# Optimization experiments

Measured on AMD Instinct MI355X. Metric: run time of the kernel, lower is better.

## Reference

```python
import math
import jax, jax.numpy as jnp
from jax import lax

D_MODEL = 2048
BATCH = 4
SEQ = 2048
DEPTH = 1
DEC_BATCH = 128
DEC_SEQ = 8

ML_HEADS = 4
ML_DK = 256
ML_DV = 512
ML_QK = ML_HEADS * ML_DK
ML_V = ML_HEADS * ML_DV
HG_HEADS = 8
HG_DK = 128
HG_DV = 256
HG_K = HG_HEADS * HG_DK
HG_V = HG_HEADS * HG_DV
D_FF = 4 * D_MODEL
CHUNK = 64
LN_EPS = 1e-5
DEEPNORM_ALPHA = (2.0 * DEPTH) ** 0.25
DEEPNORM_BETA = (8.0 * DEPTH) ** -0.25
SPLITS = (ML_QK, ML_QK, ML_V, ML_HEADS, ML_HEADS, ML_V, HG_K, HG_K, HG_V, HG_V, D_MODEL, D_MODEL)
D_IN = sum(SPLITS)


def _layernorm(x, g, b):
    xf = x.astype(jnp.float32)
    mu = jnp.mean(xf, axis=-1, keepdims=True)
    var = jnp.mean(jnp.square(xf - mu), axis=-1, keepdims=True)
    return ((xf - mu) * lax.rsqrt(var + LN_EPS) * g.astype(jnp.float32) + b.astype(jnp.float32)).astype(x.dtype)


def _split_chunks(a, nc, L):
    a = a.reshape(a.shape[:2] + (nc, L) + a.shape[3:])
    return jnp.moveaxis(a, 2, 0)


def _merge_chunks(h):
    h = jnp.moveaxis(h, 0, 2)
    return h.reshape(h.shape[:2] + (h.shape[2] * h.shape[3],) + h.shape[4:])


def _mlstm(q, k, v, ig, lf, C0, n0, m0):
    T = q.shape[2]
    L = math.gcd(T, CHUNK)
    nc = T // L
    causal = jnp.tril(jnp.ones((L, L), dtype=bool))

    def step(carry, xs):
        C, n, m = carry
        qc, kc, vc, igc, lfc = xs
        b = jnp.cumsum(lfc, axis=-1)
        logd = b[..., :, None] - b[..., None, :] + igc[..., None, :]
        logd = jnp.where(causal, logd, -jnp.inf)
        inter = b + m[..., None]
        m_t = jnp.maximum(inter, jnp.max(logd, axis=-1))
        d = jnp.exp(logd - m_t[..., None])
        w_inter = jnp.exp(inter - m_t)
        s = jnp.einsum('bhtk,bhsk->bhts', qc, kc) * d
        num = jnp.einsum('bhts,bhsv->bhtv', s, vc) + w_inter[..., None] * jnp.einsum('bhtk,bhkv->bhtv', qc, C)
        den = jnp.sum(s, axis=-1) + w_inter * jnp.einsum('bhtk,bhk->bht', qc, n)
        h = num / jnp.maximum(jnp.abs(den), jnp.exp(-m_t))[..., None]
        m_new = m_t[..., -1]
        w_end = jnp.exp(b[..., -1:] - b + igc - m_new[..., None])
        decay = jnp.exp(b[..., -1] + m - m_new)
        C_new = decay[..., None, None] * C + jnp.einsum('bhs,bhsk,bhsv->bhkv', w_end, kc, vc)
        n_new = decay[..., None] * n + jnp.einsum('bhs,bhsk->bhk', w_end, kc)
        return (C_new, n_new, m_new), h

    xs = (_split_chunks(q, nc, L), _split_chunks(k, nc, L), _split_chunks(v, nc, L),
          _split_chunks(ig, nc, L), _split_chunks(lf, nc, L))
    (C, n, m), h = lax.scan(step, (C0, n0, m0), xs)
    return _merge_chunks(h), C, n, m


def _hgrn2(q, lf, kin, i, S0):
    T = q.shape[2]
    L = math.gcd(T, CHUNK)
    nc = T // L
    causal = jnp.tril(jnp.ones((L, L), dtype=bool))

    def step(S, xs):
        qc, lfc, kc, ic = xs
        G = jnp.cumsum(lfc, axis=2)
        rel = G[:, :, :, None, :] - G[:, :, None, :, :]
        rel = jnp.where(causal[:, :, None], rel, -jnp.inf)
        a = jnp.sum(qc[:, :, :, None, :] * jnp.exp(rel) * kc[:, :, None, :, :], axis=-1)
        o = jnp.einsum('bhts,bhsv->bhtv', a, ic) + jnp.einsum('bhtk,bhkv->bhtv', qc * jnp.exp(G), S)
        G_end = G[:, :, -1]
        S_new = jnp.exp(G_end)[..., None] * S + jnp.einsum('bhsk,bhsv->bhkv', kc * jnp.exp(G_end[:, :, None] - G), ic)
        return S_new, o

    xs = (_split_chunks(q, nc, L), _split_chunks(lf, nc, L), _split_chunks(kin, nc, L), _split_chunks(i, nc, L))
    S, o = lax.scan(step, S0, xs)
    return _merge_chunks(o), S


def _heads(a, n_heads):
    B, T, _ = a.shape
    return a.reshape(B, T, n_heads, -1).transpose(0, 2, 1, 3).astype(jnp.float32)


def _unheads(h):
    B, H, T, D = h.shape
    return h.transpose(0, 2, 1, 3).reshape(B, T, H * D)


def _layer(x, C0, n0, m0, S0, lb, w_in, b_ig, b_fg, ml_norm_g, hg_norm_g,
           w_branch_a, w_branch_b, w_out, ln1_g, ln1_b, w_up, w_down, ln2_g, ln2_b):
    f32 = jnp.float32
    offs = []
    acc = 0
    for s in SPLITS[:-1]:
        acc += s
        offs.append(acc)
    proj = jnp.einsum('btd,de->bte', x, w_in)
    (ml_q, ml_k, ml_v, ml_i, ml_f, ml_o, hg_q, hg_f, hg_i, hg_g, gate_a, gate_b) = jnp.split(proj, offs, axis=-1)

    q = _heads(ml_q, ML_HEADS)
    k = _heads(ml_k, ML_HEADS) * (ML_DK ** -0.5)
    v = _heads(ml_v, ML_HEADS)
    ig = (ml_i.astype(f32) + b_ig.astype(f32)).transpose(0, 2, 1)
    lf = jax.nn.log_sigmoid(ml_f.astype(f32) + b_fg.astype(f32)).transpose(0, 2, 1)
    h, C, n, m = _mlstm(q, k, v, ig, lf, C0.astype(f32), n0.astype(f32), m0.astype(f32))
    mu = jnp.mean(h, axis=-1, keepdims=True)
    var = jnp.mean(jnp.square(h - mu), axis=-1, keepdims=True)
    h = _unheads((h - mu) * lax.rsqrt(var + LN_EPS)) * ml_norm_g.astype(f32)
    branch_a = (h * jax.nn.sigmoid(ml_o.astype(f32))).astype(x.dtype)

    hq = _heads(hg_q, HG_HEADS)
    lbh = lb.reshape(HG_HEADS, 1, HG_DK)
    f = lbh + (1.0 - lbh) * jax.nn.sigmoid(_heads(hg_f, HG_HEADS))
    o, S = _hgrn2(hq, jnp.log(f), 1.0 - f, _heads(hg_i, HG_HEADS), S0.astype(f32))
    o = o * lax.rsqrt(jnp.mean(jnp.square(o), axis=-1, keepdims=True) + LN_EPS)
    o = _unheads(o) * hg_norm_g.astype(f32)
    branch_b = (o * jax.nn.silu(hg_g.astype(f32))).astype(x.dtype)

    ya = jnp.einsum('btv,vd->btd', branch_a, w_branch_a)
    yb = jnp.einsum('btv,vd->btd', branch_b, w_branch_b)
    merged = jax.nn.sigmoid(gate_a) * ya + jax.nn.sigmoid(gate_b) * yb
    mix = jnp.einsum('btd,de->bte', merged, w_out)
    x1 = _layernorm(DEEPNORM_ALPHA * x + mix, ln1_g, ln1_b)

    hid = jnp.square(jax.nn.relu(jnp.einsum('btd,df->btf', x1, w_up)))
    ff = jnp.einsum('btf,fd->btd', hid, w_down)
    y = _layernorm(DEEPNORM_ALPHA * x1 + ff, ln2_g, ln2_b)
    dt = x.dtype
    return y, C.astype(dt), n.astype(dt), m.astype(dt), S.astype(dt)


def setup_inputs(seed: int = 0) -> dict:
    key = jax.random.key(seed)
    ks = jax.random.split(key, 24)
    f32 = jnp.float32

    def nrm(k, shape, s):
        return jax.random.normal(k, shape, f32) * s

    return {
        "x_prompt": nrm(ks[0], (BATCH, SEQ, D_MODEL), 1.0),
        "x_sample": nrm(ks[1], (DEC_BATCH, DEC_SEQ, D_MODEL), 1.0),
        "state_mlstm_C": nrm(ks[2], (DEPTH, DEC_BATCH, ML_HEADS, ML_DK, ML_DV), 1.0),
        "state_mlstm_n": nrm(ks[3], (DEPTH, DEC_BATCH, ML_HEADS, ML_DK), 1.0),
        "state_mlstm_m": jax.random.uniform(ks[4], (DEPTH, DEC_BATCH, ML_HEADS), f32, 0.0, 3.0),
        "state_hgrn_S": nrm(ks[5], (DEPTH, DEC_BATCH, HG_HEADS, HG_DK, HG_DV), 1.0),
        "hg_lb_logits": nrm(ks[6], (DEPTH + 1, HG_K), 0.1),
        "w_in": nrm(ks[7], (DEPTH, D_MODEL, D_IN), D_MODEL ** -0.5),
        "b_ig": nrm(ks[8], (DEPTH, ML_HEADS), 0.1),
        "b_fg": jnp.linspace(3.0, 6.0, ML_HEADS, dtype=f32)[None, :] + nrm(ks[9], (DEPTH, ML_HEADS), 0.1),
        "ml_norm_g": 1.0 + nrm(ks[10], (DEPTH, ML_V), 0.05),
        "hg_norm_g": 1.0 + nrm(ks[11], (DEPTH, HG_V), 0.05),
        "w_branch_a": nrm(ks[12], (DEPTH, ML_V, D_MODEL), ML_V ** -0.5),
        "w_branch_b": nrm(ks[13], (DEPTH, HG_V, D_MODEL), HG_V ** -0.5),
        "w_out": nrm(ks[14], (DEPTH, D_MODEL, D_MODEL), DEEPNORM_BETA * D_MODEL ** -0.5),
        "ln1_g": 1.0 + nrm(ks[15], (DEPTH, D_MODEL), 0.05),
        "ln1_b": nrm(ks[16], (DEPTH, D_MODEL), 0.02),
        "w_up": nrm(ks[17], (DEPTH, D_MODEL, D_FF), D_MODEL ** -0.5),
        "w_down": nrm(ks[18], (DEPTH, D_FF, D_MODEL), DEEPNORM_BETA * D_FF ** -0.5),
        "ln2_g": 1.0 + nrm(ks[19], (DEPTH, D_MODEL), 0.05),
        "ln2_b": nrm(ks[20], (DEPTH, D_MODEL), 0.02),
    }


def reference(x_prompt, x_sample, state_mlstm_C, state_mlstm_n, state_mlstm_m, state_hgrn_S,
              hg_lb_logits, w_in, b_ig, b_fg, ml_norm_g, hg_norm_g, w_branch_a, w_branch_b, w_out,
              ln1_g, ln1_b, w_up, w_down, ln2_g, ln2_b):
    dt = x_prompt.dtype
    lb_all = jnp.cumsum(jax.nn.softmax(hg_lb_logits.astype(jnp.float32), axis=0), axis=0)
    xp, xs = x_prompt, x_sample
    Cp_l, np_l, mp_l, Sp_l = [], [], [], []
    Cs_l, ns_l, ms_l, Ss_l = [], [], [], []
    for l in range(DEPTH):
        params = (lb_all[l], w_in[l], b_ig[l], b_fg[l], ml_norm_g[l], hg_norm_g[l],
                  w_branch_a[l], w_branch_b[l], w_out[l], ln1_g[l], ln1_b[l], w_up[l], w_down[l], ln2_g[l], ln2_b[l])
        C0 = jnp.zeros((BATCH, ML_HEADS, ML_DK, ML_DV), dt)
        n0 = jnp.zeros((BATCH, ML_HEADS, ML_DK), dt)
        m0 = jnp.zeros((BATCH, ML_HEADS), dt)
        S0 = jnp.zeros((BATCH, HG_HEADS, HG_DK, HG_DV), dt)
        xp, Cp, n_p, mp, Sp = _layer(xp, C0, n0, m0, S0, *params)
        xs, Cs, n_s, ms, Ss = _layer(xs, state_mlstm_C[l], state_mlstm_n[l], state_mlstm_m[l], state_hgrn_S[l], *params)
        Cp_l.append(Cp); np_l.append(n_p); mp_l.append(mp); Sp_l.append(Sp)
        Cs_l.append(Cs); ns_l.append(n_s); ms_l.append(ms); Ss_l.append(Ss)
    return (xp, xs,
            jnp.stack(Cp_l), jnp.stack(np_l), jnp.stack(mp_l), jnp.stack(Sp_l),
            jnp.stack(Cs_l), jnp.stack(ns_l), jnp.stack(ms_l), jnp.stack(Ss_l))
```

## Files before the change

### kernel.hip

```cpp
#include <hip/hip_runtime.h>
#include <hip/hip_cooperative_groups.h>
#include <cstdio>
#include <cstdint>
namespace cg = cooperative_groups;

#define LAS __attribute__((address_space(3)))
typedef unsigned short bf16_t;
typedef short bf16x8 __attribute__((ext_vector_type(8)));
typedef short bf16x4 __attribute__((ext_vector_type(4)));
typedef float f32x4 __attribute__((ext_vector_type(4)));
typedef float f32x2 __attribute__((ext_vector_type(2)));
typedef unsigned u32x4 __attribute__((ext_vector_type(4)));
typedef unsigned u32x2 __attribute__((ext_vector_type(2)));

constexpr int D = 2048, NTP = 8192, NTS = 1024, NT = 9216, DIN = 16392, NP = 16384, DFF = 8192;
constexpr int C_MLQ = 0, C_MLK = 1024, C_MLV = 2048, C_MLO = 4096, C_HGQ = 6144, C_HGF = 7168, C_HGI = 8192, C_HGG = 10240, C_GA = 12288, C_GB = 14336;
constexpr float LN_EPS = 1e-5f;
constexpr float ALPHA = 1.189207115002721f;
constexpr size_t O_Y = 0, O_CP = 18874368, O_NP = 20971520, O_MP = 20975616, O_SP = 20975632, O_CS = 22024208, O_NS = 89133072, O_MS = 89264144, O_SS = 89264656;
constexpr size_t WS_CTL = 0;
constexpr size_t WS_BAR = 4096;
constexpr size_t WS_WIN = 32768;
constexpr size_t WS_WA = WS_WIN + (size_t)NP * D * 2;
constexpr size_t WS_WB = WS_WA + (size_t)D * D * 2;
constexpr size_t WS_WOUT = WS_WB + (size_t)D * D * 2;
constexpr size_t WS_WUP = WS_WOUT + (size_t)D * D * 2;
constexpr size_t WS_WDN = WS_WUP + (size_t)DFF * D * 2;
constexpr size_t WS_XB = WS_WDN + (size_t)DFF * D * 2;
constexpr size_t WS_GATES = WS_XB + (size_t)NT * D * 2;
constexpr size_t WS_DEN = WS_GATES + (size_t)NT * 8 * 4;
constexpr size_t WS_MT = WS_DEN + (size_t)NT * 4 * 4;
constexpr size_t WS_PROJ = WS_MT + (size_t)NT * 4 * 4;
constexpr size_t WS_HA = WS_PROJ + (size_t)NT * NP * 2;
constexpr size_t WS_OB = WS_HA + (size_t)NT * D * 4;
constexpr size_t WS_BRA = WS_OB + (size_t)NT * D * 4;
constexpr size_t WS_BRB = WS_BRA + (size_t)NT * D * 2;
constexpr size_t WS_MRG = WS_BRB + (size_t)NT * D * 2;
constexpr size_t WS_PART = WS_MRG + (size_t)NT * D * 2;
constexpr size_t WS_END = WS_PART + (size_t)16 * NTS * D * 4;
constexpr size_t WS_TMP = WS_HA;
constexpr size_t WS_Z1 = WS_OB;
constexpr size_t WS_X1F = WS_PROJ;
constexpr size_t WS_X1B = WS_X1F + (size_t)NT * D * 4;
constexpr size_t WS_HID = WS_X1B + (size_t)NT * D * 2;
constexpr size_t WS_Z2 = WS_HA;
static_assert(WS_HID + (size_t)NT * DFF * 2 <= WS_HA, "overlay overflow");

constexpr int LDS_BYTES = 163840;

struct Params {
    const float *xp, *xs, *C0, *n0, *m0, *S0, *lbl, *w_in, *b_ig, *b_fg, *mlg, *hgg, *w_a, *w_b, *w_out, *ln1g, *ln1b, *w_up, *w_dn, *ln2g, *ln2b;
    float* out; unsigned char* ws;
    int ph_lo, ph_hi, rep, pad_;
};

__device__ __forceinline__ unsigned pk2(float lo, float hi) { unsigned r; asm("v_cvt_pk_bf16_f32 %0, %1, %2" : "=v"(r) : "v"(lo), "v"(hi)); return r; }
__device__ __forceinline__ float bflo(unsigned u) { return __uint_as_float(u << 16); }
__device__ __forceinline__ float bfhi(unsigned u) { return __uint_as_float(u & 0xffff0000u); }
__device__ __forceinline__ float bf1(unsigned short b) { return __uint_as_float(((unsigned)b) << 16); }
__device__ __forceinline__ float sigmoidf_(float x) { return __builtin_amdgcn_rcpf(1.f + __expf(-x)); }
__device__ __forceinline__ float wave_sum(float v) {
#pragma unroll
// ... 113 lines not shown
                    u32x4 o; o.x = pk2(v0[0], v0[1]); o.y = pk2(v0[2], v0[3]); o.z = pk2(v1[0], v1[1]); o.w = pk2(v1[2], v1[3]);
                    *(u32x4*)(rowp + bj * HALF) = o; } }
    }
};
struct EpiHid {
    static constexpr bool PERM = true, AFTER_DRAIN = false;
    bf16_t* O; int ldc;
    __device__ __forceinline__ void operator()(const f32x4 (&acc)[2][2][4][2], const Unit& u, int wr, int wc, int fr, int fq) const {
        const int row0 = u.pm * BM + wr * 64 + fr, col0 = u.pn * BM + wc * 32 + 8 * fq;
#pragma unroll
        for (int ai = 0; ai < 2; ++ai)
#pragma unroll
            for (int m = 0; m < 4; ++m) { bf16_t* rowp = O + (size_t)(row0 + ai * HALF + m * 16) * ldc + col0;
#pragma unroll
                for (int bj = 0; bj < 2; ++bj) { f32x4 v0 = acc[ai][bj][m][0], v1 = acc[ai][bj][m][1];
#pragma unroll
                    for (int e = 0; e < 4; ++e) { const float a = fmaxf(v0[e], 0.f), b = fmaxf(v1[e], 0.f); v0[e] = a * a; v1[e] = b * b; }
                    u32x4 o; o.x = pk2(v0[0], v0[1]); o.y = pk2(v0[2], v0[3]); o.z = pk2(v1[0], v1[1]); o.w = pk2(v1[2], v1[3]);
                    *(u32x4*)(rowp + bj * HALF) = o; } }
    }
};
template <int PASS> struct EpiMerge {
    static constexpr bool PERM = true, AFTER_DRAIN = false;
    const bf16_t* proj; float* tmp; bf16_t* O; bf16_t* tmpT;
    __device__ __forceinline__ void operator()(const f32x4 (&acc)[2][2][4][2], const Unit& u, int wr, int wc, int fr, int fq) const {
        const int row0 = u.pm * BM + wr * 64 + fr, col0 = u.pn * BM + wc * 32 + 8 * fq;
        const bool part = u.mode != 0;
#pragma unroll
        for (int ai = 0; ai < 2; ++ai)
#pragma unroll
            for (int m = 0; m < 4; ++m) { const size_t row = (size_t)(row0 + ai * HALF + m * 16);
#pragma unroll
                for (int bj = 0; bj < 2; ++bj) { const int col = col0 + bj * HALF;
                    const u32x4 gv = *(const u32x4*)(proj + row * NP + (PASS == 0 ? C_GA : C_GB) + col);
                    f32x4 s0, s1;
                    s0[0] = sigmoidf_(bflo(gv.x)); s0[1] = sigmoidf_(bfhi(gv.x)); s0[2] = sigmoidf_(bflo(gv.y)); s0[3] = sigmoidf_(bfhi(gv.y));
                    s1[0] = sigmoidf_(bflo(gv.z)); s1[1] = sigmoidf_(bfhi(gv.z)); s1[2] = sigmoidf_(bflo(gv.w)); s1[3] = sigmoidf_(bfhi(gv.w));
                    f32x4 v0 = acc[ai][bj][m][0] * s0, v1 = acc[ai][bj][m][1] * s1;
                    if (part) { bf16_t* tp = tmpT + ((size_t)(u.mode - 1) * NTS + (row - NTP)) * D + col;
                        if (PASS == 1) { const u32x4 pv = *(const u32x4*)tp; v0 += (f32x4){bflo(pv.x), bfhi(pv.x), bflo(pv.y), bfhi(pv.y)}; v1 += (f32x4){bflo(pv.z), bfhi(pv.z), bflo(pv.w), bfhi(pv.w)}; }
                        u32x4 o; o.x = pk2(v0[0], v0[1]); o.y = pk2(v0[2], v0[3]); o.z = pk2(v1[0], v1[1]); o.w = pk2(v1[2], v1[3]); *(u32x4*)tp = o; }
                    else { float* tp = tmp + row * D + col;
                        if (PASS == 0) { *(f32x4*)tp = v0; *(f32x4*)(tp + 4) = v1; }
                        else { v0 += *(const f32x4*)tp; v1 += *(const f32x4*)(tp + 4);
                            u32x4 o; o.x = pk2(v0[0], v0[1]); o.y = pk2(v0[2], v0[3]); o.z = pk2(v1[0], v1[1]); o.w = pk2(v1[2], v1[3]);
                            *(u32x4*)(O + row * D + col) = o; } }
                    __builtin_amdgcn_sched_barrier(0); } }
    }
};
template <bool RES_BF16> struct EpiRes {
    static constexpr bool PERM = false, AFTER_DRAIN = false;
    const float* rA; const float* rB; const bf16_t* rH; int split; bf16_t* Z; bf16_t* PT;
    __device__ __forceinline__ void operator()(const f32x4 (&acc)[2][2][4][2], const Unit& u, int wr, int wc, int fr, int fq) const {
        const int row0 = u.pm * BM + wr * 64 + fr, col0 = u.pn * BM + wc * 32 + 4 * fq;
        const bool part = u.mode != 0;
#pragma unroll
        for (int ai = 0; ai < 2; ++ai)
#pragma unroll
            for (int m = 0; m < 4; ++m) { const int row = row0 + ai * HALF + m * 16;
                const float* rp = (row < split ? rA + (size_t)row * D : rB + (size_t)(row - split) * D) + col0;
                const bf16_t* hp = rH + (size_t)row * D + col0;
                bf16_t* zp = Z + (size_t)row * D + col0;
#pragma unroll
                for (int bj = 0; bj < 2; ++bj)
#pragma unroll
                    for (int n = 0; n < 2; ++n) {
                        if (part) { const f32x4 a = acc[ai][bj][m][n]; u32x2 o; o.x = pk2(a[0], a[1]); o.y = pk2(a[2], a[3]); *(u32x2*)(PT + ((size_t)(u.mode - 1) * NTS + (row - NTP)) * D + col0 + bj * HALF + n * 16) = o; }
// ... 151 lines not shown
    for (int row = gw; row < NT; row += NGW) {
        const float* xr = row < NTP ? p.xp + (size_t)row * D : p.xs + (size_t)(row - NTP) * D;
        float gs[8];
#pragma unroll
        for (int e = 0; e < 8; ++e) gs[e] = 0.f;
#pragma unroll
        for (int j = 0; j < 8; ++j) {
            const f32x4 v = ((const f32x4*)xr)[lane + 64 * j];
            u32x2 o; o.x = pk2(v[0], v[1]); o.y = pk2(v[2], v[3]);
            ((u32x2*)(XB + (size_t)row * D))[lane + 64 * j] = o;
#pragma unroll
            for (int q = 0; q < 8; ++q) { const f32x4 wv = *(const LAS f32x4*)(wg + q * 2048 + 4 * (lane + 64 * j));
                gs[q] += (v[0] * wv[0] + v[1] * wv[1]) + (v[2] * wv[2] + v[3] * wv[3]); }
        }
#pragma unroll
        for (int e = 0; e < 8; ++e) gs[e] = wave_sum(gs[e]);
        if (lane < 4) { float gi = lane == 0 ? gs[0] : lane == 1 ? gs[1] : lane == 2 ? gs[2] : gs[3];
            float gf = lane == 0 ? gs[4] : lane == 1 ? gs[5] : lane == 2 ? gs[6] : gs[7];
            GATES[(size_t)row * 8 + lane] = gi + p.b_ig[lane];
            GATES[(size_t)row * 8 + 4 + lane] = log_sigmoid_(gf + p.b_fg[lane]); }
    }
}

template <bool IS_ML>
__device__ __forceinline__ void chain_item(const Params& p, LAS unsigned char* lds, int bh, int sl) {
    constexpr int DK = IS_ML ? 256 : 128, NPC = DK / 64, NRB = DK / 16;
    constexpr int QS = (DK + 8) * 2, TS = 144, VRS = 272;
    constexpr int OFF_Q = 0, OFF_K = OFF_Q + 64 * QS, OFF_KT = OFF_K + 64 * QS, OFF_VT = OFF_KT + DK * TS, OFF_VR = OFF_VT + 128 * TS, OFF_P = OFF_VR + 64 * VRS, OFF_SM = OFF_P + 64 * TS;
    static_assert(OFF_SM + 10240 + 16 <= LDS_BYTES, "chain LDS");
    const int tid = threadIdx.x, lane = tid & 63, w = tid >> 6, g = lane >> 4, c16 = lane & 15;
    const int b = IS_ML ? (bh >> 2) : (bh >> 3), h = IS_ML ? (bh & 3) : (bh & 7);
    const bool isden = IS_ML && sl == 4;
    const int qcol = IS_ML ? C_MLQ + h * 256 : C_HGQ + h * 128, kcol = IS_ML ? C_MLK + h * 256 : C_HGF + h * 128;
    const int vcol = IS_ML ? C_MLV + h * 512 + (isden ? 0 : sl) * 128 : C_HGI + h * 256 + sl * 128;
    const bf16_t* proj = (const bf16_t*)(p.ws + WS_PROJ);
    const float* GATES = (const float*)(p.ws + WS_GATES);
    const size_t tok0 = (size_t)b * 2048;
    LAS unsigned char* Q = lds + OFF_Q; LAS unsigned char* Kr = lds + OFF_K; LAS unsigned char* KT = lds + OFF_KT;
    LAS unsigned char* VT = lds + OFF_VT; LAS unsigned char* VR = lds + OFF_VR; LAS unsigned char* P = lds + OFF_P;
    LAS float* SM = (LAS float*)(lds + OFF_SM);
    LAS float* SMW = SM + w * 320;
    const int prow = tid >> 3, pseg = tid & 7;
    u32x4 pq[NPC], pk[NPC], pv[2]; float pig = 0.f, plf = 0.f;
    auto prefetch = [&](int c) {
        const bf16_t* rp = proj + (tok0 + c * 64 + prow) * NP;
#pragma unroll
        for (int i = 0; i < NPC; ++i) { pq[i] = *(const u32x4*)(rp + qcol + i * 64 + pseg * 8); pk[i] = *(const u32x4*)(rp + kcol + i * 64 + pseg * 8); }
        if (!isden) {
#pragma unroll
            for (int i = 0; i < 2; ++i) pv[i] = *(const u32x4*)(rp + vcol + i * 64 + pseg * 8); }
        if (IS_ML) { pig = GATES[(tok0 + c * 64 + lane) * 8 + h]; plf = GATES[(tok0 + c * 64 + lane) * 8 + 4 + h]; }
    };
    prefetch(0);
    f32x4 S[NRB];
#pragma unroll
    for (int i = 0; i < NRB; ++i) S[i] = (f32x4){0.f, 0.f, 0.f, 0.f};
    float m_prev = 0.f;
    float lbk = 0.f;
    if (!IS_ML) { const int k = tid & 127; lbk = sigmoidf_(p.lbl[h * 128 + k] - p.lbl[1024 + h * 128 + k]); }
    float* OUT = (float*)(p.ws + (IS_ML ? WS_HA : WS_OB));
    const int ocol = IS_ML ? h * 512 + sl * 128 + w * 16 + c16 : h * 256 + sl * 128 + w * 16 + c16;

    for (int c = 0; c < 32; ++c) {
#pragma unroll
        for (int i = 0; i < NPC; ++i) { *(LAS u32x4*)(Q + prow * QS + (i * 64 + pseg * 8) * 2) = pq[i]; *(LAS u32x4*)(Kr + prow * QS + (i * 64 + pseg * 8) * 2) = pk[i]; }
        if (!isden) {
#pragma unroll
            for (int i = 0; i < 2; ++i) *(LAS u32x4*)(VR + prow * VRS + (i * 64 + pseg * 8) * 2) = pv[i]; }
        const float ig = pig, lf = plf;
        if (c + 1 < 32) prefetch(c + 1);
        LDS_BAR();
        float a_t = 0.f, M_t = 0.f, wint = 1.f, mt = 0.f, decay = 1.f, m_new = 0.f;
        if (IS_ML) {
            float bt = lf;
#pragma unroll
            for (int o = 1; o < 64; o <<= 1) { const float y = __shfl_up(bt, o); if (lane >= o) bt += y; }
            a_t = ig - bt;
            float cm = a_t;
#pragma unroll
            for (int o = 1; o < 64; o <<= 1) { const float y = __shfl_up(cm, o); if (lane >= o) cm = fmaxf(cm, y); }
            M_t = fmaxf(m_prev, cm);
            const float M_end = __shfl(M_t, 63), b_end = __shfl(bt, 63);
            wint = __expf(m_prev - M_t); mt = bt + M_t;
            const float wend = __expf(a_t - M_end);
            decay = __expf(m_prev - M_end); m_new = b_end + M_end;
            SMW[lane] = a_t; SMW[64 + lane] = M_t; SMW[128 + lane] = wint; SMW[192 + lane] = mt; SMW[256 + lane] = wend;
            LDS_WAIT();
            { const int sp = tid & 31, seg = tid >> 5;
                const f32x2 wv = *(const LAS f32x2*)(SMW + 256 + 2 * sp); const float w0 = wv[0] * 0.0625f, w1 = wv[1] * 0.0625f;
                const u32x4 r0a = *(const LAS u32x4*)(Kr + (2 * sp) * QS + seg * 32), r0b = *(const LAS u32x4*)(Kr + (2 * sp) * QS + seg * 32 + 16);
                const u32x4 r1a = *(const LAS u32x4*)(Kr + (2 * sp + 1) * QS + seg * 32), r1b = *(const LAS u32x4*)(Kr + (2 * sp + 1) * QS + seg * 32 + 16);
                const unsigned x0[8] = {r0a.x, r0a.y, r0a.z, r0a.w, r0b.x, r0b.y, r0b.z, r0b.w};
                const unsigned x1[8] = {r1a.x, r1a.y, r1a.z, r1a.w, r1b.x, r1b.y, r1b.z, r1b.w};
#pragma unroll
                for (int e = 0; e < 8; ++e) {
                    *(LAS unsigned*)(KT + (seg * 16 + 2 * e) * TS + sp * 4) = pk2(bflo(x0[e]) * w0, bflo(x1[e]) * w1);
                    *(LAS unsigned*)(KT + (seg * 16 + 2 * e + 1) * TS + sp * 4) = pk2(bfhi(x0[e]) * w0, bfhi(x1[e]) * w1); }
            }
        } else {
            const int k = tid & 127, tq = tid >> 7;
            float G[16], kc[16], qv[16];
            float run = 0.f;
#pragma unroll
            for (int i = 0; i < 16; ++i) { const int t = tq * 16 + i;
// ... 15 lines not shown
                const float d0 = Gend - (pre + G[i]), d1 = Gend - (pre + G[i + 1]);
                const float kg0 = kc[i] * __expf(d0), kg1 = kc[i + 1] * __expf(d1);
                const float qg0 = qv[i] * __expf(-d0), qg1 = qv[i + 1] * __expf(-d1);
                const unsigned kp = pk2(kg0, kg1), qp = pk2(qg0, qg1);
                kt[i >> 1] = kp;
                *(LAS unsigned short*)(Kr + (tq * 16 + i) * QS + k * 2) = (unsigned short)(kp & 0xffffu);
                *(LAS unsigned short*)(Kr + (tq * 16 + i + 1) * QS + k * 2) = (unsigned short)(kp >> 16);
                *(LAS unsigned short*)(Q + (tq * 16 + i) * QS + k * 2) = (unsigned short)(qp & 0xffffu);
                *(LAS unsigned short*)(Q + (tq * 16 + i + 1) * QS + k * 2) = (unsigned short)(qp >> 16); }
            *(LAS u32x4*)(KT + k * TS + tq * 32) = (u32x4){kt[0], kt[1], kt[2], kt[3]};
            *(LAS u32x4*)(KT + k * TS + tq * 32 + 16) = (u32x4){kt[4], kt[5], kt[6], kt[7]};
        }
        if (!isden && tid < 256) { const int sp = tid & 31, seg = tid >> 5;
            const u32x4 r0a = *(const LAS u32x4*)(VR + (2 * sp) * VRS + seg * 32), r0b = *(const LAS u32x4*)(VR + (2 * sp) * VRS + seg * 32 + 16);
            const u32x4 r1a = *(const LAS u32x4*)(VR + (2 * sp + 1) * VRS + seg * 32), r1b = *(const LAS u32x4*)(VR + (2 * sp + 1) * VRS + seg * 32 + 16);
            const unsigned x0[8] = {r0a.x, r0a.y, r0a.z, r0a.w, r0b.x, r0b.y, r0b.z, r0b.w};
            const unsigned x1[8] = {r1a.x, r1a.y, r1a.z, r1a.w, r1b.x, r1b.y, r1b.z, r1b.w};
#pragma unroll
            for (int e = 0; e < 8; ++e) {
                *(LAS unsigned*)(VT + (seg * 16 + 2 * e) * TS + sp * 4) = (x0[e] & 0xffffu) | (x1[e] << 16);
                *(LAS unsigned*)(VT + (seg * 16 + 2 * e + 1) * TS + sp * 4) = (x0[e] >> 16) | (x1[e] & 0xffff0000u); }
        }
        if (!IS_ML) LDS_BAR();
        { const int tr = w >> 1;
#pragma unroll
            for (int ti = 0; ti < 2; ++ti) { const int tc = (w & 1) * 2 + ti;
                f32x4 acc = (f32x4){0.f, 0.f, 0.f, 0.f};
                if (tc <= tr) {
#pragma unroll
                    for (int kk = 0; kk < DK / 32; ++kk) {
                        const bf16x8 A = *(const LAS bf16x8*)(Q + (tr * 16 + c16) * QS + (kk * 32 + g * 8) * 2);
                        const bf16x8 B = *(const LAS bf16x8*)(Kr + (tc * 16 + c16) * QS + (kk * 32 + g * 8) * 2);
                        acc = __builtin_amdgcn_mfma_f32_16x16x32_bf16(A, B, acc, 0, 0, 0); }
                }
                const int s = tc * 16 + c16;
                float as_ = 0.f; f32x4 Mv = (f32x4){0.f, 0.f, 0.f, 0.f};
                if (IS_ML) { as_ = SMW[s]; Mv = *(const LAS f32x4*)(SMW + 64 + tr * 16 + g * 4); }
#pragma unroll
                for (int j = 0; j < 4; ++j) { const int t = tr * 16 + g * 4 + j;
                    float v = acc[j];
                    if (IS_ML) { v = v * 0.0625f * __expf(fminf(as_ - Mv[j], 0.f)); }
                    v = (s <= t) ? v : 0.f;
                    *(LAS unsigned short*)(P + t * TS + s * 2) = (unsigned short)(pk2(v, 0.f) & 0xffffu); }
            }
        }
        LDS_BAR();
        if (!isden || w == 0) {
            bf16x8 Bv[2];
            if (isden) { const short one = (c16 == 0) ? (short)0x3F80 : (short)0;
                Bv[0] = (bf16x8){one, one, one, one, one, one, one, one}; Bv[1] = Bv[0]; }
            else {
#pragma unroll
                for (int ks = 0; ks < 2; ++ks) Bv[ks] = *(const LAS bf16x8*)(VT + (w * 16 + c16) * TS + (ks * 32 + g * 8) * 2); }
            if (!IS_ML) {
#pragma unroll
                for (int rb = 0; rb < NRB; ++rb) { const f32x4 dv = *(const LAS f32x4*)(SM + 512 + rb * 16 + g * 4); S[rb] = S[rb] * dv; } }
            f32x4 o2[4];
// ... 8 lines not shown
                for (int tt = 0; tt < 4; ++tt) {
                    const u32x2 a0 = *(const LAS u32x2*)(Q + (tt * 16 + c16) * QS + ((2 * i) * 16 + g * 4) * 2);
                    const u32x2 a1 = *(const LAS u32x2*)(Q + (tt * 16 + c16) * QS + ((2 * i + 1) * 16 + g * 4) * 2);
                    const u32x4 au = (u32x4){a0.x, a0.y, a1.x, a1.y};
                    o2[tt] = __builtin_amdgcn_mfma_f32_16x16x32_bf16(__builtin_bit_cast(bf16x8, au), Bs, o2[tt], 0, 0, 0); }
                if ((i & 1) == 1) __builtin_amdgcn_sched_barrier(0);
            }
            if (IS_ML) {
#pragma unroll
                for (int tt = 0; tt < 4; ++tt) o2[tt] = o2[tt] * *(const LAS f32x4*)(SMW + 128 + tt * 16 + g * 4); }
#pragma unroll
            for (int tt = 0; tt < 4; ++tt) {
#pragma unroll
                for (int ks = 0; ks < 2; ++ks) { const bf16x8 A = *(const LAS bf16x8*)(P + (tt * 16 + c16) * TS + (ks * 32 + g * 8) * 2);
                    o2[tt] = __builtin_amdgcn_mfma_f32_16x16x32_bf16(A, Bv[ks], o2[tt], 0, 0, 0); } }
#pragma unroll
            for (int tt = 0; tt < 4; ++tt)
#pragma unroll
                for (int j = 0; j < 4; ++j) { const int t = tt * 16 + g * 4 + j;
                    const float v = o2[tt][j];
                    const size_t tok = tok0 + c * 64 + t;
                    if (isden) { const float mtt = SMW[192 + t];
                        if (c16 == 0) { ((float*)(p.ws + WS_DEN))[tok * 4 + h] = v; ((float*)(p.ws + WS_MT))[tok * 4 + h] = mtt; } }
                    else OUT[tok * D + ocol] = v; }
            __builtin_amdgcn_sched_barrier(0);
#pragma unroll
            for (int rb = 0; rb < NRB; ++rb) {
                f32x4 acc = IS_ML ? S[rb] * decay : S[rb];
#pragma unroll
                for (int ks = 0; ks < 2; ++ks) { const bf16x8 A = *(const LAS bf16x8*)(KT + (rb * 16 + c16) * TS + (ks * 32 + g * 8) * 2);
                    acc = __builtin_amdgcn_mfma_f32_16x16x32_bf16(A, Bv[ks], acc, 0, 0, 0); }
                S[rb] = acc;
                if ((rb & 3) == 3) __builtin_amdgcn_sched_barrier(0); }
        }
        m_prev = m_new;
        LDS_BAR();
    }
    if (IS_ML) {
        if (!isden) { float* Co = p.out + O_CP + (size_t)bh * 256 * 512 + sl * 128 + w * 16 + c16;
#pragma unroll
            for (int rb = 0; rb < NRB; ++rb)
#pragma unroll
                for (int j = 0; j < 4; ++j) Co[(size_t)(rb * 16 + g * 4 + j) * 512] = S[rb][j]; }
        else if (w == 0) {
            if (c16 == 0) {
#pragma unroll
                for (int rb = 0; rb < NRB; ++rb)
// ... 101 lines not shown
        const float* __restrict__ src = (IS_ML ? p.C0 : p.S0) + (size_t)bh * K * V + col;
        float* __restrict__ dst = p.out + (IS_ML ? O_CS : O_SS) + (size_t)bh * K * V + col;
        f32x4 acc[8], vv[8];
#pragma unroll
        for (int t = 0; t < 8; ++t) { acc[t] = (f32x4){0.f, 0.f, 0.f, 0.f}; vv[t] = *(const LAS f32x4*)(VV + t * V + col); }
        for (int r0 = 0; r0 < NR; r0 += U) {
            f32x4 cv[U];
#pragma unroll
            for (int u = 0; u < U; ++u) cv[u] = __builtin_nontemporal_load((const f32x4*)(src + (size_t)(rg + RG * (r0 + u)) * V));
#pragma unroll
            for (int u = 0; u < U; ++u) { const int k = rg + RG * (r0 + u);
                const f32x4 q0 = *(const LAS f32x4*)(A16 + k * 16), q1 = *(const LAS f32x4*)(A16 + k * 16 + 4), k0 = *(const LAS f32x4*)(A16 + k * 16 + 8), k1 = *(const LAS f32x4*)(A16 + k * 16 + 12);
                const float dec = IS_ML ? decay : DEC[k];
                f32x4 cn = cv[u] * dec;
#pragma unroll
                for (int t = 0; t < 4; ++t) { acc[t] += cv[u] * q0[t]; acc[4 + t] += cv[u] * q1[t]; cn += vv[t] * k0[t]; cn += vv[4 + t] * k1[t]; }
                __builtin_nontemporal_store(cn, (f32x4*)(dst + (size_t)k * V));
                __builtin_amdgcn_sched_barrier(0); }
        }
#pragma unroll
        for (int t = 0; t < 8; ++t) *(LAS f32x4*)(RED + (rg * 8 + t) * V + col) = acc[t];
    }
    __syncthreads();
    { float* OUT = (float*)(p.ws + (IS_ML ? WS_HA : WS_OB));
        for (int idx = tid; idx < 8 * CG; idx += 512) { const int t = idx / CG, col = (idx % CG) * 4;
            f32x4 sacc = (f32x4){0.f, 0.f, 0.f, 0.f};
#pragma unroll
            for (int r = 0; r < RG; ++r) sacc += *(const LAS f32x4*)(RED + (r * 8 + t) * V + col);
            if (IS_ML) { float wi = wint[0];
#pragma unroll
                for (int u = 1; u < 8; ++u) wi = (t == u) ? wint[u] : wi;
                sacc *= wi; }
#pragma unroll
            for (int s = 0; s < 8; ++s) sacc += *(const LAS f32x4*)(VV + s * V + col) * PP[t * 8 + s];
            *(f32x4*)(OUT + (tok0 + t) * D + h * V + col) = sacc; } }
    __syncthreads();
}

constexpr int N_ML_CHAIN = 80, N_HG_CHAIN = 64, N_ML_STREAM = 512, N_HG_STREAM = 1024;
constexpr int N_REC_ITEMS = N_ML_CHAIN + N_HG_CHAIN + N_ML_STREAM + N_HG_STREAM;
#ifndef RECMASK
#define RECMASK 15
#endif
__device__ __forceinline__ int queue_next(unsigned* ctr, LAS int* slot) {
    if (threadIdx.x == 0) *slot = (int)atomicAdd(ctr, 1u);
    __syncthreads();
    const int it = *slot;
    __syncthreads();
    return it;
}
__device__ __forceinline__ void phase_rec(const Params& p, LAS unsigned char* lds, int cbase) {
    unsigned* ctr = (unsigned*)(p.ws + WS_CTL) + cbase;
    LAS int* slot = (LAS int*)(lds + LDS_BYTES - 16);
    if (RECMASK & 1) for (;;) { const int it = queue_next(ctr + 0, slot); if (it >= N_ML_CHAIN) break; chain_item<true>(p, lds, it / 5, it % 5); }
    if (RECMASK & 2) for (;;) { const int it = queue_next(ctr + 1, slot); if (it >= N_HG_CHAIN) break; chain_item<false>(p, lds, it >> 1, it & 1); }
    if (RECMASK & 4) for (;;) { const int it = queue_next(ctr + 2, slot); if (it >= N_ML_STREAM) break; stream_item<true>(p, lds, it); }
    if (RECMASK & 8) for (;;) { const int it = queue_next(ctr + 3, slot); if (it >= N_HG_STREAM) break; stream_item<false>(p, lds, it); }
}

__device__ __forceinline__ void phase_branch(const Params& p) {
    const int lane = threadIdx.x & 63, gw = blockIdx.x * 8 + (threadIdx.x >> 6), NGW = gridDim.x * 8;
    const bf16_t* proj = (const bf16_t*)(p.ws + WS_PROJ);
    const float* HA = (const float*)(p.ws + WS_HA); const float* OB = (const float*)(p.ws + WS_OB);
    const float* DEN = (const float*)(p.ws + WS_DEN); const float* MT = (const float*)(p.ws + WS_MT);
    bf16_t* BRA = (bf16_t*)(p.ws + WS_BRA); bf16_t* BRB = (bf16_t*)(p.ws + WS_BRB);
    for (int row = gw; row < NT; row += NGW) {
#pragma unroll
        for (int h = 0; h < 4; ++h) {
            const float* hp = HA + (size_t)row * D + h * 512 + lane * 8;
            f32x4 v0 = *(const f32x4*)hp, v1 = *(const f32x4*)(hp + 4);
            const float den = DEN[(size_t)row * 4 + h], mtt = MT[(size_t)row * 4 + h];
            const float inv = 1.f / fmaxf(fabsf(den), expf(-mtt));
            v0 *= inv; v1 *= inv;
            const float mu = wave_sum((v0[0] + v0[1]) + (v0[2] + v0[3]) + (v1[0] + v1[1]) + (v1[2] + v1[3])) * (1.f / 512.f);
            v0 -= mu; v1 -= mu;
            const float var = wave_sum((v0[0] * v0[0] + v0[1] * v0[1]) + (v0[2] * v0[2] + v0[3] * v0[3]) + (v1[0] * v1[0] + v1[1] * v1[1]) + (v1[2] * v1[2] + v1[3] * v1[3])) * (1.f / 512.f);
            const float rstd = 1.f / sqrtf(var + LN_EPS);
            const f32x4 g0 = *(const f32x4*)(p.mlg + h * 512 + lane * 8), g1 = *(const f32x4*)(p.mlg + h * 512 + lane * 8 + 4);
            const u32x4 ov = *(const u32x4*)(proj + (size_t)row * NP + C_MLO + h * 512 + lane * 8);
            const float og[8] = {bflo(ov.x), bfhi(ov.x), bflo(ov.y), bfhi(ov.y), bflo(ov.z), bfhi(ov.z), bflo(ov.w), bfhi(ov.w)};
            float r[8];
#pragma unroll
            for (int e = 0; e < 4; ++e) { r[e] = v0[e] * rstd * g0[e] * sigmoidf_(og[e]); r[4 + e] = v1[e] * rstd * g1[e] * sigmoidf_(og[4 + e]); }
            u32x4 o; o.x = pk2(r[0], r[1]); o.y = pk2(r[2], r[3]); o.z = pk2(r[4], r[5]); o.w = pk2(r[6], r[7]);
            *(u32x4*)(BRA + (size_t)row * D + h * 512 + lane * 8) = o;
        }
#pragma unroll
        for (int h = 0; h < 8; ++h) {
            const f32x4 v = *(const f32x4*)(OB + (size_t)row * D + h * 256 + lane * 4);
            const float ms = wave_sum((v[0] * v[0] + v[1] * v[1]) + (v[2] * v[2] + v[3] * v[3])) * (1.f / 256.f);
            const float rstd = 1.f / sqrtf(ms + LN_EPS);
            const f32x4 g = *(const f32x4*)(p.hgg + h * 256 + lane * 4);
            const u32x2 gv = *(const u32x2*)(proj + (size_t)row * NP + C_HGG + h * 256 + lane * 4);
            const float gg[4] = {bflo(gv.x), bfhi(gv.x), bflo(gv.y), bfhi(gv.y)};
            float r[4];
#pragma unroll
            for (int e = 0; e < 4; ++e) r[e] = v[e] * rstd * g[e] * gg[e] * sigmoidf_(gg[e]);
            u32x2 o; o.x = pk2(r[0], r[1]); o.y = pk2(r[2], r[3]);
            *(u32x2*)(BRB + (size_t)row * D + h * 256 + lane * 4) = o;
        }
    }
}

template <bool FIRST>
__device__ __forceinline__ void phase_ln(const bf16_t* Z, const float* RTF, const bf16_t* RTH, const bf16_t* PT, const float* gam, const float* bet, float* OF, bf16_t* OBF) {
    const int lane = threadIdx.x & 63, gw = blockIdx.x * 8 + (threadIdx.x >> 6), NGW = gridDim.x * 8;
    for (int row = gw; row < NT; row += NGW) {
        f32x4 v[8]; float s = 0.f;
        if (row < NTP) { const u32x2* zr = (const u32x2*)(Z + (size_t)row * D);
#pragma unroll
            for (int j = 0; j < 8; ++j) { const u32x2 h = zr[lane + 64 * j]; v[j] = (f32x4){bflo(h.x), bfhi(h.x), bflo(h.y), bfhi(h.y)}; } }
        else {
// ... 19 lines not shown
            if (FIRST) { u32x2 ob; ob.x = pk2(o[0], o[1]); ob.y = pk2(o[2], o[3]); ((u32x2*)(OBF + (size_t)row * D))[lane + 64 * j] = ob; }
            else ((f32x4*)(OF + (size_t)row * D))[lane + 64 * j] = o; }
    }
}

constexpr int N_PHASES = 10;
#ifndef PHMASK
#define PHMASK 1023
#endif
#ifndef PROBE_DUP
#define PROBE_DUP -1
#endif
#define PH_BEGIN(k) if ((k) > p.ph_lo && (k) < p.ph_hi) xcd_barrier(xb); if ((PHMASK & (1 << (k))) && (k) >= p.ph_lo && (k) < p.ph_hi)
__global__ void __launch_bounds__(512, 2) mega(Params p) {
    extern __shared__ __attribute__((aligned(16))) unsigned char shm[];
    LAS unsigned char* lds = (LAS unsigned char*)shm;
    cg::grid_group grid = cg::this_grid();
    if (p.ph_lo < 0) grid.sync();
    volatile LAS unsigned* xst = (volatile LAS unsigned*)(lds + LDS_BYTES - 32);
    if (threadIdx.x == 0) { xst[0] = 0u; xst[1] = 0u; }
    __syncthreads();
    const XcdBarrier xb = xcd_barrier_post((unsigned*)(p.ws + WS_BAR), xst);
    PH_BEGIN(0) phase_prep(p, lds);
    PH_BEGIN(1) { pg8::StaticOrder S; S.init(NT, NP, D, gridDim.x, blockIdx.x); pg8::Gemm g{(const bf16_t*)(p.ws + WS_XB), (const bf16_t*)(p.ws + WS_WIN), NT, NP, D};
        pg8::EpiProj E{(bf16_t*)(p.ws + WS_PROJ), NP}; pg8::gemm_phase(lds, g, S, E); }
    PH_BEGIN(2) phase_rec(p, lds, 0);
    PH_BEGIN(3) phase_branch(p);
    PH_BEGIN(4) {
        pg8::TailOrder S; S.init(D, gridDim.x, blockIdx.x);
        { pg8::Gemm g{(const bf16_t*)(p.ws + WS_BRA), (const bf16_t*)(p.ws + WS_WA), NT, D, D};
            pg8::EpiMerge<0> E{(const bf16_t*)(p.ws + WS_PROJ), (float*)(p.ws + WS_TMP), (bf16_t*)(p.ws + WS_MRG), (bf16_t*)(p.ws + WS_PART)}; pg8::gemm_phase(lds, g, S, E); }
        __syncthreads();
        { pg8::Gemm g{(const bf16_t*)(p.ws + WS_BRB), (const bf16_t*)(p.ws + WS_WB), NT, D, D};
            pg8::EpiMerge<1> E{(const bf16_t*)(p.ws + WS_PROJ), (float*)(p.ws + WS_TMP), (bf16_t*)(p.ws + WS_MRG), (bf16_t*)(p.ws + WS_PART)}; pg8::gemm_phase(lds, g, S, E); }
        xcd_barrier(xb);
        { const u32x2* tz = (const u32x2*)(p.ws + WS_PART); u32x2* mo = (u32x2*)((bf16_t*)(p.ws + WS_MRG) + (size_t)NTP * D);
            for (int i = blockIdx.x * 512 + threadIdx.x; i < NTS * D / 4; i += gridDim.x * 512) { f32x4 v = (f32x4){0.f, 0.f, 0.f, 0.f};
#pragma unroll
                for (int sidx = 0; sidx < 8; ++sidx) { const u32x2 h = tz[(size_t)sidx * (NTS * D / 4) + i]; v += (f32x4){bflo(h.x), bfhi(h.x), bflo(h.y), bfhi(h.y)}; }
                u32x2 o; o.x = pk2(v[0], v[1]); o.y = pk2(v[2], v[3]); mo[i] = o; } }
    }
    PH_BEGIN(5) { pg8::TailOrder S; S.init(D, gridDim.x, blockIdx.x); pg8::Gemm g{(const bf16_t*)(p.ws + WS_MRG), (const bf16_t*)(p.ws + WS_WOUT), NT, D, D};
        pg8::EpiRes<false> E{p.xp, p.xs, nullptr, NTP, (bf16_t*)(p.ws + WS_Z1), (bf16_t*)(p.ws + WS_PART)}; pg8::gemm_phase(lds, g, S, E); }
    PH_BEGIN(6) phase_ln<true>((const bf16_t*)(p.ws + WS_Z1), p.xs, nullptr, (const bf16_t*)(p.ws + WS_PART), p.ln1g, p.ln1b, nullptr, (bf16_t*)(p.ws + WS_X1B));
    PH_BEGIN(7) { pg8::StaticOrder S; S.init(NT, DFF, D, gridDim.x, blockIdx.x); pg8::Gemm g{(const bf16_t*)(p.ws + WS_X1B), (const bf16_t*)(p.ws + WS_WUP), NT, DFF, D};
        pg8::EpiHid E{(bf16_t*)(p.ws + WS_HID), DFF}; pg8::gemm_phase(lds, g, S, E); }
    PH_BEGIN(8) { pg8::TailOrder S; S.init(DFF, gridDim.x, blockIdx.x); pg8::Gemm g{(const bf16_t*)(p.ws + WS_HID), (const bf16_t*)(p.ws + WS_WDN), NT, D, DFF};
        pg8::EpiRes<true> E{nullptr, nullptr, (const bf16_t*)(p.ws + WS_X1B), NT, (bf16_t*)(p.ws + WS_Z2), (bf16_t*)(p.ws + WS_PART)}; pg8::gemm_phase(lds, g, S, E); }
    PH_BEGIN(9) phase_ln<false>((const bf16_t*)(p.ws + WS_Z2), nullptr, (const bf16_t*)(p.ws + WS_X1B), (const bf16_t*)(p.ws + WS_PART), p.ln2g, p.ln2b, p.out + O_Y, nullptr);
}

#ifndef MK_MULTI
#define MK_MULTI 0
#endif
extern "C" void kernel_launch(void* const* d_in, const int* in_sizes, int n_in, void* d_out, int out_size, void* d_ws, size_t ws_size, hipStream_t stream) {
    static int grid = 0;
    if (grid == 0) {
// ... 25 lines not shown
```

Before: 1.925 ms.

## Store recurrence outputs and merge temp in bf16, precompute mLSTM gate scans

The recurrence outputs (HA/OB) and the merge-pass temporary are now stored as bf16 instead of fp32, which halves their global write and read traffic. The mLSTM per-chunk prefix sums and running max of the gates are computed ahead of time in a gate_scan pass during phase 1 and read back as one vector load, so the recurrence's serial chunk loop no longer does the shuffle scans. The intra-chunk QK MFMA loop now shares the A-fragment load across two column tiles. The cost is lower intermediate precision and an extra workspace buffer.

```diff
diff --git a/kernel.hip b/kernel.hip
--- a/kernel.hip
+++ b/kernel.hip
@@ -37,7 +37,8 @@
 constexpr size_t WS_BRB = WS_BRA + (size_t)NT * D * 2;
 constexpr size_t WS_MRG = WS_BRB + (size_t)NT * D * 2;
 constexpr size_t WS_PART = WS_MRG + (size_t)NT * D * 2;
-constexpr size_t WS_END = WS_PART + (size_t)16 * NTS * D * 4;
+constexpr size_t WS_GSCAN = WS_PART + (size_t)16 * NTS * D * 4;
+constexpr size_t WS_END = WS_GSCAN + (size_t)NTP * 16 * 4;
 constexpr size_t WS_TMP = WS_HA;
 constexpr size_t WS_Z1 = WS_OB;
 constexpr size_t WS_X1F = WS_PROJ;
@@ -197,7 +198,7 @@
 };
 template <int PASS> struct EpiMerge {
     static constexpr bool PERM = true, AFTER_DRAIN = false;
-    const bf16_t* proj; float* tmp; bf16_t* O; bf16_t* tmpT;
+    const bf16_t* proj; bf16_t* tmp; bf16_t* O; bf16_t* tmpT;
     __device__ __forceinline__ void operator()(const f32x4 (&acc)[2][2][4][2], const Unit& u, int wr, int wc, int fr, int fq) const {
         const int row0 = u.pm * BM + wr * 64 + fr, col0 = u.pn * BM + wc * 32 + 8 * fq;
         const bool part = u.mode != 0;
@@ -215,9 +216,9 @@
                     if (part) { bf16_t* tp = tmpT + ((size_t)(u.mode - 1) * NTS + (row - NTP)) * D + col;
                         if (PASS == 1) { const u32x4 pv = *(const u32x4*)tp; v0 += (f32x4){bflo(pv.x), bfhi(pv.x), bflo(pv.y), bfhi(pv.y)}; v1 += (f32x4){bflo(pv.z), bfhi(pv.z), bflo(pv.w), bfhi(pv.w)}; }
                         u32x4 o; o.x = pk2(v0[0], v0[1]); o.y = pk2(v0[2], v0[3]); o.z = pk2(v1[0], v1[1]); o.w = pk2(v1[2], v1[3]); *(u32x4*)tp = o; }
-                    else { float* tp = tmp + row * D + col;
-                        if (PASS == 0) { *(f32x4*)tp = v0; *(f32x4*)(tp + 4) = v1; }
-                        else { v0 += *(const f32x4*)tp; v1 += *(const f32x4*)(tp + 4);
+                    else { bf16_t* tp = tmp + row * D + col;
+                        if (PASS == 0) { u32x4 o; o.x = pk2(v0[0], v0[1]); o.y = pk2(v0[2], v0[3]); o.z = pk2(v1[0], v1[1]); o.w = pk2(v1[2], v1[3]); *(u32x4*)tp = o; }
+                        else { const u32x4 pv = *(const u32x4*)tp; v0 += (f32x4){bflo(pv.x), bfhi(pv.x), bflo(pv.y), bfhi(pv.y)}; v1 += (f32x4){bflo(pv.z), bfhi(pv.z), bflo(pv.w), bfhi(pv.w)};
                             u32x4 o; o.x = pk2(v0[0], v0[1]); o.y = pk2(v0[2], v0[3]); o.z = pk2(v1[0], v1[1]); o.w = pk2(v1[2], v1[3]);
                             *(u32x4*)(O + row * D + col) = o; } }
                     __builtin_amdgcn_sched_barrier(0); } }
@@ -415,6 +416,22 @@
     }
 }
 
+__device__ __forceinline__ void gate_scan(const Params& p) {
+    const int lane = threadIdx.x & 63, gw = blockIdx.x * 8 + (threadIdx.x >> 6);
+    if (gw >= (NTP / 64) * 4) return;
+    const int chunk = gw >> 2, h = gw & 3; const size_t tok = (size_t)chunk * 64 + lane;
+    const float* GATES = (const float*)(p.ws + WS_GATES);
+    const float ig = GATES[tok * 8 + h], lf = GATES[tok * 8 + 4 + h];
+    float bt = lf;
+#pragma unroll
+    for (int o = 1; o < 64; o <<= 1) { const float y = __shfl_up(bt, o); if (lane >= o) bt += y; }
+    const float a_t = ig - bt;
+    float cm = a_t;
+#pragma unroll
+    for (int o = 1; o < 64; o <<= 1) { const float y = __shfl_up(cm, o); if (lane >= o) cm = fmaxf(cm, y); }
+    *(f32x4*)((float*)(p.ws + WS_GSCAN) + (tok * 4 + h) * 4) = (f32x4){bt, a_t, cm, 0.f};
+}
+
 template <bool IS_ML>
 __device__ __forceinline__ void chain_item(const Params& p, LAS unsigned char* lds, int bh, int sl) {
     constexpr int DK = IS_ML ? 256 : 128, NPC = DK / 64, NRB = DK / 16;
@@ -427,14 +444,14 @@
     const int qcol = IS_ML ? C_MLQ + h * 256 : C_HGQ + h * 128, kcol = IS_ML ? C_MLK + h * 256 : C_HGF + h * 128;
     const int vcol = IS_ML ? C_MLV + h * 512 + (isden ? 0 : sl) * 128 : C_HGI + h * 256 + sl * 128;
     const bf16_t* proj = (const bf16_t*)(p.ws + WS_PROJ);
-    const float* GATES = (const float*)(p.ws + WS_GATES);
+    const float* GSCAN = (const float*)(p.ws + WS_GSCAN);
     const size_t tok0 = (size_t)b * 2048;
     LAS unsigned char* Q = lds + OFF_Q; LAS unsigned char* Kr = lds + OFF_K; LAS unsigned char* KT = lds + OFF_KT;
     LAS unsigned char* VT = lds + OFF_VT; LAS unsigned char* VR = lds + OFF_VR; LAS unsigned char* P = lds + OFF_P;
     LAS float* SM = (LAS float*)(lds + OFF_SM);
     LAS float* SMW = SM + w * 320;
     const int prow = tid >> 3, pseg = tid & 7;
-    u32x4 pq[NPC], pk[NPC], pv[2]; float pig = 0.f, plf = 0.f;
+    u32x4 pq[NPC], pk[NPC], pv[2]; f32x4 pgs = (f32x4){0.f, 0.f, 0.f, 0.f};
     auto prefetch = [&](int c) {
         const bf16_t* rp = proj + (tok0 + c * 64 + prow) * NP;
 #pragma unroll
@@ -442,7 +459,7 @@
         if (!isden) {
 #pragma unroll
             for (int i = 0; i < 2; ++i) pv[i] = *(const u32x4*)(rp + vcol + i * 64 + pseg * 8); }
-        if (IS_ML) { pig = GATES[(tok0 + c * 64 + lane) * 8 + h]; plf = GATES[(tok0 + c * 64 + lane) * 8 + 4 + h]; }
+        if (IS_ML) pgs = *(const f32x4*)(GSCAN + ((tok0 + c * 64 + lane) * 4 + h) * 4);
     };
     prefetch(0);
     f32x4 S[NRB];
@@ -451,7 +468,7 @@
     float m_prev = 0.f;
     float lbk = 0.f;
     if (!IS_ML) { const int k = tid & 127; lbk = sigmoidf_(p.lbl[h * 128 + k] - p.lbl[1024 + h * 128 + k]); }
-    float* OUT = (float*)(p.ws + (IS_ML ? WS_HA : WS_OB));
+    bf16_t* OUT = (bf16_t*)(p.ws + (IS_ML ? WS_HA : WS_OB));
     const int ocol = IS_ML ? h * 512 + sl * 128 + w * 16 + c16 : h * 256 + sl * 128 + w * 16 + c16;
 
     for (int c = 0; c < 32; ++c) {
@@ -460,19 +477,14 @@
         if (!isden) {
 #pragma unroll
             for (int i = 0; i < 2; ++i) *(LAS u32x4*)(VR + prow * VRS + (i * 64 + pseg * 8) * 2) = pv[i]; }
-        const float ig = pig, lf = plf;
+        const f32x4 gs = pgs;
         if (c + 1 < 32) prefetch(c + 1);
         LDS_BAR();
         float a_t = 0.f, M_t = 0.f, wint = 1.f, mt = 0.f, decay = 1.f, m_new = 0.f;
         if (IS_ML) {
-            float bt = lf;
-#pragma unroll
-            for (int o = 1; o < 64; o <<= 1) { const float y = __shfl_up(bt, o); if (lane >= o) bt += y; }
-            a_t = ig - bt;
-            float cm = a_t;
-#pragma unroll
-            for (int o = 1; o < 64; o <<= 1) { const float y = __shfl_up(cm, o); if (lane >= o) cm = fmaxf(cm, y); }
-            M_t = fmaxf(m_prev, cm);
+            const float bt = gs[0];
+            a_t = gs[1];
+            M_t = fmaxf(m_prev, gs[2]);
             const float M_end = __shfl(M_t, 63), b_end = __shfl(bt, 63);
             wint = __expf(m_prev - M_t); mt = bt + M_t;
             const float wend = __expf(a_t - M_end);
@@ -534,17 +546,21 @@
                 *(LAS unsigned*)(VT + (seg * 16 + 2 * e + 1) * TS + sp * 4) = (x0[e] >> 16) | (x1[e] & 0xffff0000u); }
         }
         if (!IS_ML) LDS_BAR();
-        { const int tr = w >> 1;
-#pragma unroll
-            for (int ti = 0; ti < 2; ++ti) { const int tc = (w & 1) * 2 + ti;
-                f32x4 acc = (f32x4){0.f, 0.f, 0.f, 0.f};
-                if (tc <= tr) {
-#pragma unroll
-                    for (int kk = 0; kk < DK / 32; ++kk) {
-                        const bf16x8 A = *(const LAS bf16x8*)(Q + (tr * 16 + c16) * QS + (kk * 32 + g * 8) * 2);
-                        const bf16x8 B = *(const LAS bf16x8*)(Kr + (tc * 16 + c16) * QS + (kk * 32 + g * 8) * 2);
-                        acc = __builtin_amdgcn_mfma_f32_16x16x32_bf16(A, B, acc, 0, 0, 0); }
-                }
+        { const int tr = w >> 1, tc0 = (w & 1) * 2;
+            f32x4 pacc[2] = {(f32x4){0.f, 0.f, 0.f, 0.f}, (f32x4){0.f, 0.f, 0.f, 0.f}};
+            if (tc0 <= tr) {
+                const bool two = (tc0 + 1 <= tr);
+#pragma unroll
+                for (int kk = 0; kk < DK / 32; ++kk) {
+                    const bf16x8 A = *(const LAS bf16x8*)(Q + (tr * 16 + c16) * QS + (kk * 32 + g * 8) * 2);
+                    const bf16x8 B0 = *(const LAS bf16x8*)(Kr + (tc0 * 16 + c16) * QS + (kk * 32 + g * 8) * 2);
+                    pacc[0] = __builtin_amdgcn_mfma_f32_16x16x32_bf16(A, B0, pacc[0], 0, 0, 0);
+                    if (two) { const bf16x8 B1 = *(const LAS bf16x8*)(Kr + ((tc0 + 1) * 16 + c16) * QS + (kk * 32 + g * 8) * 2);
+                        pacc[1] = __builtin_amdgcn_mfma_f32_16x16x32_bf16(A, B1, pacc[1], 0, 0, 0); } }
+            }
+#pragma unroll
+            for (int ti = 0; ti < 2; ++ti) { const int tc = tc0 + ti;
+                const f32x4 acc = pacc[ti];
                 const int s = tc * 16 + c16;
                 float as_ = 0.f; f32x4 Mv = (f32x4){0.f, 0.f, 0.f, 0.f};
                 if (IS_ML) { as_ = SMW[s]; Mv = *(const LAS f32x4*)(SMW + 64 + tr * 16 + g * 4); }
@@ -599,7 +615,7 @@
                     const size_t tok = tok0 + c * 64 + t;
                     if (isden) { const float mtt = SMW[192 + t];
                         if (c16 == 0) { ((float*)(p.ws + WS_DEN))[tok * 4 + h] = v; ((float*)(p.ws + WS_MT))[tok * 4 + h] = mtt; } }
-                    else OUT[tok * D + ocol] = v; }
+                    else OUT[tok * D + ocol] = (bf16_t)(pk2(v, 0.f) & 0xffffu); }
             __builtin_amdgcn_sched_barrier(0);
 #pragma unroll
             for (int rb = 0; rb < NRB; ++rb) {
@@ -747,7 +763,7 @@
         for (int t = 0; t < 8; ++t) *(LAS f32x4*)(RED + (rg * 8 + t) * V + col) = acc[t];
     }
     __syncthreads();
-    { float* OUT = (float*)(p.ws + (IS_ML ? WS_HA : WS_OB));
+    { bf16_t* OUT = (bf16_t*)(p.ws + (IS_ML ? WS_HA : WS_OB));
         for (int idx = tid; idx < 8 * CG; idx += 512) { const int t = idx / CG, col = (idx % CG) * 4;
             f32x4 sacc = (f32x4){0.f, 0.f, 0.f, 0.f};
 #pragma unroll
@@ -758,7 +774,7 @@
                 sacc *= wi; }
 #pragma unroll
             for (int s = 0; s < 8; ++s) sacc += *(const LAS f32x4*)(VV + s * V + col) * PP[t * 8 + s];
-            *(f32x4*)(OUT + (tok0 + t) * D + h * V + col) = sacc; } }
+            u32x2 ob; ob.x = pk2(sacc[0], sacc[1]); ob.y = pk2(sacc[2], sacc[3]); *(u32x2*)(OUT + (tok0 + t) * D + h * V + col) = ob; } }
     __syncthreads();
 }
 
@@ -786,14 +802,14 @@
 __device__ __forceinline__ void phase_branch(const Params& p) {
     const int lane = threadIdx.x & 63, gw = blockIdx.x * 8 + (threadIdx.x >> 6), NGW = gridDim.x * 8;
     const bf16_t* proj = (const bf16_t*)(p.ws + WS_PROJ);
-    const float* HA = (const float*)(p.ws + WS_HA); const float* OB = (const float*)(p.ws + WS_OB);
+    const bf16_t* HA = (const bf16_t*)(p.ws + WS_HA); const bf16_t* OB = (const bf16_t*)(p.ws + WS_OB);
     const float* DEN = (const float*)(p.ws + WS_DEN); const float* MT = (const float*)(p.ws + WS_MT);
     bf16_t* BRA = (bf16_t*)(p.ws + WS_BRA); bf16_t* BRB = (bf16_t*)(p.ws + WS_BRB);
     for (int row = gw; row < NT; row += NGW) {
 #pragma unroll
         for (int h = 0; h < 4; ++h) {
-            const float* hp = HA + (size_t)row * D + h * 512 + lane * 8;
-            f32x4 v0 = *(const f32x4*)hp, v1 = *(const f32x4*)(hp + 4);
+            const u32x4 hv = *(const u32x4*)(HA + (size_t)row * D + h * 512 + lane * 8);
+            f32x4 v0 = (f32x4){bflo(hv.x), bfhi(hv.x), bflo(hv.y), bfhi(hv.y)}, v1 = (f32x4){bflo(hv.z), bfhi(hv.z), bflo(hv.w), bfhi(hv.w)};
             const float den = DEN[(size_t)row * 4 + h], mtt = MT[(size_t)row * 4 + h];
             const float inv = 1.f / fmaxf(fabsf(den), expf(-mtt));
             v0 *= inv; v1 *= inv;
@@ -812,7 +828,8 @@
         }
 #pragma unroll
         for (int h = 0; h < 8; ++h) {
-            const f32x4 v = *(const f32x4*)(OB + (size_t)row * D + h * 256 + lane * 4);
+            const u32x2 ovv = *(const u32x2*)(OB + (size_t)row * D + h * 256 + lane * 4);
+            const f32x4 v = (f32x4){bflo(ovv.x), bfhi(ovv.x), bflo(ovv.y), bfhi(ovv.y)};
             const float ms = wave_sum((v[0] * v[0] + v[1] * v[1]) + (v[2] * v[2] + v[3] * v[3])) * (1.f / 256.f);
             const float rstd = 1.f / sqrtf(ms + LN_EPS);
             const f32x4 g = *(const f32x4*)(p.hgg + h * 256 + lane * 4);
@@ -878,17 +895,18 @@
     __syncthreads();
     const XcdBarrier xb = xcd_barrier_post((unsigned*)(p.ws + WS_BAR), xst);
     PH_BEGIN(0) phase_prep(p, lds);
-    PH_BEGIN(1) { pg8::StaticOrder S; S.init(NT, NP, D, gridDim.x, blockIdx.x); pg8::Gemm g{(const bf16_t*)(p.ws + WS_XB), (const bf16_t*)(p.ws + WS_WIN), NT, NP, D};
+    PH_BEGIN(1) { gate_scan(p);
+        pg8::StaticOrder S; S.init(NT, NP, D, gridDim.x, blockIdx.x); pg8::Gemm g{(const bf16_t*)(p.ws + WS_XB), (const bf16_t*)(p.ws + WS_WIN), NT, NP, D};
         pg8::EpiProj E{(bf16_t*)(p.ws + WS_PROJ), NP}; pg8::gemm_phase(lds, g, S, E); }
     PH_BEGIN(2) phase_rec(p, lds, 0);
     PH_BEGIN(3) phase_branch(p);
     PH_BEGIN(4) {
         pg8::TailOrder S; S.init(D, gridDim.x, blockIdx.x);
         { pg8::Gemm g{(const bf16_t*)(p.ws + WS_BRA), (const bf16_t*)(p.ws + WS_WA), NT, D, D};
-            pg8::EpiMerge<0> E{(const bf16_t*)(p.ws + WS_PROJ), (float*)(p.ws + WS_TMP), (bf16_t*)(p.ws + WS_MRG), (bf16_t*)(p.ws + WS_PART)}; pg8::gemm_phase(lds, g, S, E); }
+            pg8::EpiMerge<0> E{(const bf16_t*)(p.ws + WS_PROJ), (bf16_t*)(p.ws + WS_TMP), (bf16_t*)(p.ws + WS_MRG), (bf16_t*)(p.ws + WS_PART)}; pg8::gemm_phase(lds, g, S, E); }
         __syncthreads();
         { pg8::Gemm g{(const bf16_t*)(p.ws + WS_BRB), (const bf16_t*)(p.ws + WS_WB), NT, D, D};
-            pg8::EpiMerge<1> E{(const bf16_t*)(p.ws + WS_PROJ), (float*)(p.ws + WS_TMP), (bf16_t*)(p.ws + WS_MRG), (bf16_t*)(p.ws + WS_PART)}; pg8::gemm_phase(lds, g, S, E); }
+            pg8::EpiMerge<1> E{(const bf16_t*)(p.ws + WS_PROJ), (bf16_t*)(p.ws + WS_TMP), (bf16_t*)(p.ws + WS_MRG), (bf16_t*)(p.ws + WS_PART)}; pg8::gemm_phase(lds, g, S, E); }
         xcd_barrier(xb);
         { const u32x2* tz = (const u32x2*)(p.ws + WS_PART); u32x2* mo = (u32x2*)((bf16_t*)(p.ws + WS_MRG) + (size_t)NTP * D);
             for (int i = blockIdx.x * 512 + threadIdx.x; i < NTS * D / 4; i += gridDim.x * 512) { f32x4 v = (f32x4){0.f, 0.f, 0.f, 0.f};
```

New measurement: 1.895 ms. Within noise of the previous version (-1.6%).
